# Kernel tuning notes

Measured on AMD Instinct MI355X. Metric: run time of the kernel, lower is better.

## Reference

```python
"""Hybrid decoder trunk: 2 layers of parallel head groups (differential attention | causal multi-scale pooling) + SwiGLU FFN.

Inputs:
  x          (BATCH, SEQ, D_MODEL)            residual-stream input
  norm1_g    (DEPTH, D_MODEL)                 pre-mixer RMSNorm gains
  w_in       (DEPTH, D_MODEL, IN_WIDTH)       single combined input projection [q | k | v | pool]
  lam_qk     (DEPTH, 4, DIFF_HEAD_DIM)        lambda re-parameterisation vectors (q1, k1, q2, k2)
  subln_g    (DEPTH, DIFF_V_DIM)              per-head RMSNorm gain of differential attention
  pool_w     (DEPTH, N_POOL_GROUPS, C, C)     per-group linear map of the pooling mixer
  pool_scale (DEPTH, POOL_WIDTH)              per-channel scale of the pooling mixer
  w_out      (DEPTH, MIX_WIDTH, D_MODEL)      single output projection over concatenated head groups
  norm2_g    (DEPTH, D_MODEL)                 pre-FFN RMSNorm gains
  w_gate, w_up (DEPTH, D_MODEL, D_FF); w_down (DEPTH, D_FF, D_MODEL)  SwiGLU FFN
  final_g    (D_MODEL,)                       final RMSNorm gain
Output: (BATCH, SEQ, D_MODEL)
"""
import math
import jax, jax.numpy as jnp
from jax import lax

D_MODEL = 1024
BATCH = 8
SEQ = 2048
DEPTH = 2

MIX_WIDTH = D_MODEL
ATTN_WIDTH = MIX_WIDTH // 2
POOL_WIDTH = MIX_WIDTH - ATTN_WIDTH
N_DIFF_HEADS = 4
DIFF_HEAD_DIM = ATTN_WIDTH // N_DIFF_HEADS // 2
DIFF_V_DIM = 2 * DIFF_HEAD_DIM
POOL_WINDOWS = (2, 4, 8, 16)
N_POOL_GROUPS = len(POOL_WINDOWS)
POOL_GROUP_DIM = POOL_WIDTH // N_POOL_GROUPS
IN_WIDTH = 3 * ATTN_WIDTH + POOL_WIDTH
FF_MULTIPLE = 256
D_FF = ((8 * D_MODEL + 3 * FF_MULTIPLE - 1) // (3 * FF_MULTIPLE)) * FF_MULTIPLE
Q_BLOCK = 128
NORM_EPS = 1e-5


def rms_norm(x, g):
    xf = x.astype(jnp.float32)
    y = xf * lax.rsqrt(jnp.mean(xf * xf, axis=-1, keepdims=True) + NORM_EPS)
    return (y * g.astype(jnp.float32)).astype(x.dtype)


def lambda_init(layer):
    return 0.8 - 0.6 * math.exp(-0.3 * layer)


def diff_attention(q, k, v, lam):
    """q, k: (B, S, H, 2, d); v: (B, S, H, 2d); lam: scalar f32.
    Causal (softmax(q1 k1^T) - lam * softmax(q2 k2^T)) v, swept over 128-query blocks
    against the causal key prefix. Returns (B, S, H, 2d)."""
    seq = q.shape[1]
    scale = DIFF_HEAD_DIM ** -0.5
    q1 = jnp.transpose(q[:, :, :, 0, :], (0, 2, 1, 3)) * scale
    q2 = jnp.transpose(q[:, :, :, 1, :], (0, 2, 1, 3)) * scale
    k1 = jnp.transpose(k[:, :, :, 0, :], (0, 2, 1, 3))
    k2 = jnp.transpose(k[:, :, :, 1, :], (0, 2, 1, 3))
    vh = jnp.transpose(v, (0, 2, 1, 3)).astype(jnp.float32)
    outs = []
    for blk in range(seq // Q_BLOCK):
        start = blk * Q_BLOCK
        end = start + Q_BLOCK
        mask = jnp.arange(end)[None, :] <= (start + jnp.arange(Q_BLOCK))[:, None]
        s1 = jnp.einsum('bhqd,bhkd->bhqk', q1[:, :, start:end], k1[:, :, :end]).astype(jnp.float32)
        s2 = jnp.einsum('bhqd,bhkd->bhqk', q2[:, :, start:end], k2[:, :, :end]).astype(jnp.float32)
        s1 = jnp.where(mask, s1, -jnp.inf)
        s2 = jnp.where(mask, s2, -jnp.inf)
        attn = jax.nn.softmax(s1, axis=-1) - lam * jax.nn.softmax(s2, axis=-1)
        outs.append(jnp.einsum('bhqk,bhkv->bhqv', attn, vh[:, :, :end]))
    o = jnp.concatenate(outs, axis=2)
    return jnp.transpose(o, (0, 2, 1, 3)).astype(v.dtype)


def causal_multiscale_pool(u, pool_w, pool_scale):
    """u: (B, S, POOL_WIDTH). Group g: trailing mean over POOL_WINDOWS[g] positions
    (cumulative-sum form, count clipped at the sequence start) minus the token,
    then per-group linear map; finally per-channel scale."""
    seq = u.shape[1]
    pos_count = (jnp.arange(seq) + 1)[None, :, None]
    ys = []
    for g, w in enumerate(POOL_WINDOWS):
        ug = u[..., g * POOL_GROUP_DIM:(g + 1) * POOL_GROUP_DIM].astype(jnp.float32)
        cs = jnp.cumsum(ug, axis=1)
        prev = jnp.pad(cs, ((0, 0), (w, 0), (0, 0)))[:, :seq]
        count = jnp.minimum(pos_count, w).astype(jnp.float32)
        resid = (cs - prev) / count - ug
        ys.append(jnp.einsum('bsc,cd->bsd', resid, pool_w[g].astype(jnp.float32)))
    y = jnp.concatenate(ys, axis=-1) * pool_scale.astype(jnp.float32)
    return y.astype(u.dtype)


def setup_inputs(seed: int = 0) -> dict:
    key = jax.random.key(seed)
    ks = jax.random.split(key, 14)
    f32 = jnp.float32
    def nrm(k, shape, fan_in):
        return jax.random.normal(k, shape, f32) * (fan_in ** -0.5)
    def gain(k, shape):
        return 1.0 + 0.02 * jax.random.normal(k, shape, f32)
    return {
        "x": jax.random.normal(ks[0], (BATCH, SEQ, D_MODEL), f32),
        "norm1_g": gain(ks[1], (DEPTH, D_MODEL)),
        "w_in": nrm(ks[2], (DEPTH, D_MODEL, IN_WIDTH), D_MODEL),
        "lam_qk": 0.1 * jax.random.normal(ks[3], (DEPTH, 4, DIFF_HEAD_DIM), f32),
        "subln_g": gain(ks[4], (DEPTH, DIFF_V_DIM)),
        "pool_w": nrm(ks[5], (DEPTH, N_POOL_GROUPS, POOL_GROUP_DIM, POOL_GROUP_DIM), POOL_GROUP_DIM),
        "pool_scale": gain(ks[6], (DEPTH, POOL_WIDTH)),
        "w_out": nrm(ks[7], (DEPTH, MIX_WIDTH, D_MODEL), MIX_WIDTH),
        "norm2_g": gain(ks[8], (DEPTH, D_MODEL)),
        "w_gate": nrm(ks[9], (DEPTH, D_MODEL, D_FF), D_MODEL),
        "w_up": nrm(ks[10], (DEPTH, D_MODEL, D_FF), D_MODEL),
        "w_down": nrm(ks[11], (DEPTH, D_FF, D_MODEL), D_FF),
        "final_g": gain(ks[12], (D_MODEL,)),
    }


def reference(x, norm1_g, w_in, lam_qk, subln_g, pool_w, pool_scale, w_out,
              norm2_g, w_gate, w_up, w_down, final_g):
    bsz, seq, _ = x.shape
    for layer in range(DEPTH):
        lam0 = lambda_init(layer)
        h = rms_norm(x, norm1_g[layer])
        proj = jnp.einsum('bsd,de->bse', h, w_in[layer])
        q = proj[..., :ATTN_WIDTH].reshape(bsz, seq, N_DIFF_HEADS, 2, DIFF_HEAD_DIM)
        k = proj[..., ATTN_WIDTH:2 * ATTN_WIDTH].reshape(bsz, seq, N_DIFF_HEADS, 2, DIFF_HEAD_DIM)
        v = proj[..., 2 * ATTN_WIDTH:3 * ATTN_WIDTH].reshape(bsz, seq, N_DIFF_HEADS, DIFF_V_DIM)
        u = proj[..., 3 * ATTN_WIDTH:]
        lq = lam_qk[layer].astype(jnp.float32)
        lam = (jnp.exp(jnp.sum(lq[0] * lq[1])) - jnp.exp(jnp.sum(lq[2] * lq[3])) + lam0)
        a = diff_attention(q, k, v, lam)
        a = (rms_norm(a, subln_g[layer]) * (1.0 - lam0)).reshape(bsz, seq, ATTN_WIDTH)
        p = causal_multiscale_pool(u, pool_w[layer], pool_scale[layer])
        mixed = jnp.concatenate([a, p], axis=-1)
        x = x + jnp.einsum('bse,ed->bsd', mixed, w_out[layer])
        h2 = rms_norm(x, norm2_g[layer])
        gate = jnp.einsum('bsd,df->bsf', h2, w_gate[layer])
        up = jnp.einsum('bsd,df->bsf', h2, w_up[layer])
        x = x + jnp.einsum('bsf,fd->bsd', jax.nn.silu(gate) * up, w_down[layer])
    return rms_norm(x, final_g)
```

## Files before the change

kernel.hip:

```cpp
#include <hip/hip_runtime.h>
#include <cstdio>
#include <cstdint>
#include <cmath>

constexpr int BATCH = 8, SEQ = 2048, DM = 1024, DEPTH = 2, M = BATCH * SEQ;
constexpr int NH = 4, DV = 128, ATTW = 512, INW = 2048, DFF = 2816, NGU = 2 * DFF;
constexpr float EPS = 1e-5f;
constexpr float C2 = 0.125f * 1.4426950408889634f;
constexpr float LAM0_0 = 0.2f, LAM0_1 = 0.35550906759096926f;
constexpr int NSSQ = 16;

#define MK_ONE_LAUNCH 1
#define MK_NAIVE_MASK 0u
namespace pg8 {
#define PG8_LAS __attribute__((address_space(3)))
typedef unsigned short bf16_t;
typedef short bf16x8 __attribute__((ext_vector_type(8)));
typedef float f32x4 __attribute__((ext_vector_type(4)));
typedef unsigned u32x4 __attribute__((ext_vector_type(4)));
constexpr int BM = 256, BK = 64, HALF = 128, HTB = HALF * BK * 2  , STAGE_BYTES = 8 * HTB, NXCD = 8, WGM = 8;

__host__ __device__ __forceinline__ int lds_byte(int r, int c) { const int st = (r >> 4) * 2 + (c >> 5), rr = r & 15, cc = c & 31, ob = rr * 64 + cc * 2; return st * 1024 + (ob ^ (((ob >> 9) & 1) << 5)); }
__host__ __device__ __forceinline__ void stage_rc(int b, int& R, int& C) { const int st = b / 1024, sb = b % 1024, swz = sb ^ (((sb >> 9) & 1) << 5); R = (st >> 1) * 16 + swz / 64; C = (st & 1) * 32 + (swz % 64) / 2; }
__host__ __device__ __forceinline__ int perm32(int rho) { const int n = rho >> 4, i = rho & 15; return 8 * (i >> 2) + 4 * n + (i & 3); }
// ... 6 lines not shown
    __host__ __device__ void init(int M, int N, int G_, int c_) { nM = M / BM; nN = N / BM; nwg = nM * nN; G = G_; c = c_; }
    __host__ __device__ bool next(int i, Unit& u) const {
        const long L = (long)i * G + c; if (L >= nwg) return false;
        int wgid = (int)L; { const int q = nwg / NXCD, r = nwg % NXCD, xcd = wgid % NXCD, off = wgid / NXCD; wgid = (xcd < r ? xcd * (q + 1) : r * (q + 1) + (xcd - r) * q) + off; }
        const int nig = WGM * nN, gid = wgid / nig, fm = gid * WGM, gsz = (nM - fm) < WGM ? (nM - fm) : WGM;
        u.pm = fm + ((wgid % nig) % gsz); u.pn = (wgid % nig) / gsz; return true;
    }
    __device__ __forceinline__ void a_ready(const Unit&) const {}
    __device__ __forceinline__ void done(const Unit&) const {}
};

__device__ __forceinline__ unsigned cvt_pk_bf16(float lo, float hi) { unsigned r; asm volatile("v_cvt_pk_bf16_f32 %0, %1, %2" : "=v"(r) : "v"(lo), "v"(hi)); return r; }
__device__ __forceinline__ float rstd16(const float* SSQ, int row) {
    const f32x4* p = (const f32x4*)(SSQ + (size_t)row * NSSQ); const f32x4 a = p[0], b = p[1], c = p[2], d = p[3];
    const float s = ((a[0] + a[1]) + (a[2] + a[3])) + ((b[0] + b[1]) + (b[2] + b[3])) + ((c[0] + c[1]) + (c[2] + c[3])) + ((d[0] + d[1]) + (d[2] + d[3]));
    return 1.0f / sqrtf(s * (1.0f / DM) + EPS);
}
struct EpiProj {
    static constexpr bool PERM = true, AFTER_DRAIN = false;
    bf16_t* O; const float* SSQ;
    __device__ __forceinline__ void operator()(const f32x4 (&acc)[2][2][4][2], const Unit& u, int wr, int wc, int fr, int fq) const {
        const int row0 = u.pm * BM + wr * 64 + fr, col0 = u.pn * BM + wc * 32 + 8 * fq;
        const float qs = (u.pn < 2) ? C2 : 1.0f;
#pragma unroll
        for (int ai = 0; ai < 2; ++ai)
#pragma unroll
            for (int m = 0; m < 4; ++m) { const int row = row0 + ai * HALF + m * 16; const float r = rstd16(SSQ, row) * qs; bf16_t* rowp = O + (size_t)row * INW + col0;
#pragma unroll
                for (int bj = 0; bj < 2; ++bj) { const f32x4 v0 = acc[ai][bj][m][0] * r, v1 = acc[ai][bj][m][1] * r;
                    u32x4 w; w.x = cvt_pk_bf16(v0[0], v0[1]); w.y = cvt_pk_bf16(v0[2], v0[3]); w.z = cvt_pk_bf16(v1[0], v1[1]); w.w = cvt_pk_bf16(v1[2], v1[3]);
                    *(u32x4*)(rowp + bj * HALF) = w; } }
    }
};
struct EpiSwiglu {
    static constexpr bool PERM = true, AFTER_DRAIN = false;
    bf16_t* O; const float* SSQ;
    __device__ __forceinline__ void operator()(const f32x4 (&acc)[2][2][4][2], const Unit& u, int wr, int wc, int fr, int fq) const {
        const int row0 = u.pm * BM + wr * 64 + fr, col0 = u.pn * HALF + wc * 32 + 8 * fq;
#pragma unroll
        for (int ai = 0; ai < 2; ++ai)
#pragma unroll
            for (int m = 0; m < 4; ++m) { const int row = row0 + ai * HALF + m * 16; const float r = rstd16(SSQ, row); float hv[8];
#pragma unroll
                for (int n = 0; n < 2; ++n)
#pragma unroll
                    for (int q = 0; q < 4; ++q) { const float g = acc[ai][0][m][n][q] * r, up = acc[ai][1][m][n][q] * r;
                        hv[4 * n + q] = g * __builtin_amdgcn_rcpf(1.0f + __builtin_amdgcn_exp2f(-1.4426950408889634f * g)) * up; }
                u32x4 w; w.x = cvt_pk_bf16(hv[0], hv[1]); w.y = cvt_pk_bf16(hv[2], hv[3]); w.z = cvt_pk_bf16(hv[4], hv[5]); w.w = cvt_pk_bf16(hv[6], hv[7]);
                *(u32x4*)(O + (size_t)row * DFF + col0) = w; }
    }
};
struct EpiRes {
    static constexpr bool PERM = true, AFTER_DRAIN = false;
    const float* base; float* out; bf16_t* XB; const float* gain; float* SSQ;
    __device__ __forceinline__ void operator()(const f32x4 (&acc)[2][2][4][2], const Unit& u, int wr, int wc, int fr, int fq) const {
        const int row0 = u.pm * BM + wr * 64 + fr, col0 = u.pn * BM + wc * 32 + 8 * fq;
        f32x4 gv[2][2];
#pragma unroll
        for (int bj = 0; bj < 2; ++bj)
#pragma unroll
            for (int n = 0; n < 2; ++n) gv[bj][n] = XB ? *(const f32x4*)(gain + col0 + bj * HALF + 4 * n) : (f32x4){0.f, 0.f, 0.f, 0.f};
#pragma unroll
        for (int ai = 0; ai < 2; ++ai)
#pragma unroll
            for (int m = 0; m < 4; ++m) { const int row = row0 + ai * HALF + m * 16; const size_t off = (size_t)row * DM + col0; float ss = 0.f;
#pragma unroll
                for (int bj = 0; bj < 2; ++bj) { f32x4 x0 = *(const f32x4*)(base + off + bj * HALF), x1 = *(const f32x4*)(base + off + bj * HALF + 4);
                    x0 += acc[ai][bj][m][0]; x1 += acc[ai][bj][m][1];
                    *(f32x4*)(out + off + bj * HALF) = x0; *(f32x4*)(out + off + bj * HALF + 4) = x1;
                    ss += ((x0[0] * x0[0] + x0[1] * x0[1]) + (x0[2] * x0[2] + x0[3] * x0[3])) + ((x1[0] * x1[0] + x1[1] * x1[1]) + (x1[2] * x1[2] + x1[3] * x1[3]));
                    if (XB) { const f32x4 y0 = x0 * gv[bj][0], y1 = x1 * gv[bj][1];
                        u32x4 w; w.x = cvt_pk_bf16(y0[0], y0[1]); w.y = cvt_pk_bf16(y0[2], y0[3]); w.z = cvt_pk_bf16(y1[0], y1[1]); w.w = cvt_pk_bf16(y1[2], y1[3]);
                        *(u32x4*)(XB + off + bj * HALF) = w; } }
                ss += __shfl_xor(ss, 16); ss += __shfl_xor(ss, 32);
                if (fq == 0) SSQ[(size_t)row * NSSQ + 4 * u.pn + wc] = ss;
                asm volatile("" ::: "memory"); }
    }
};

template <class Epi, class Sched, bool ALIGN_EPI = false, bool SP2 = false>
__device__ __forceinline__ void gemm_phase(PG8_LAS unsigned char* lds, const Gemm g, const Sched& S, const Epi& E) {
    int tid_o = threadIdx.x; asm volatile("" : "+v"(tid_o));
    const int tid = tid_o, wid = __builtin_amdgcn_readfirstlane(tid >> 6), lane = tid & 63, wr = wid >> 2, wc = wid & 3, fr = lane & 15, fq = lane >> 4;
    const int K = g.K, nt = K / BK;
    unsigned voffA[2], voffB[2];
#pragma unroll
    for (int i = 0; i < 2; ++i) { int R, C; stage_rc(tid * 16 + i * 8192, R, C); const int Rb = Epi::PERM ? ((R & ~31) + perm32(R & 31)) : R;
        voffA[i] = (unsigned)(R * K + C) * 2u; voffB[i] = (unsigned)(Rb * K + C) * 2u; }
    const size_t kstep = (size_t)(BK * 2);
    const size_t hstep = (size_t)HALF * K * 2;
    const size_t tstep = 2 * hstep;
    const unsigned ldsw = (unsigned)wid * 1024u;
    const int aoff = lds_byte(wr * 64 + fr, fq * 8), boff = lds_byte(wc * 32 + fr, fq * 8);
#define PG8_SA(b, h) (((b) * 2 + (h)) * HTB)
#define PG8_SB(b, h) ((4 + (b) * 2 + (h)) * HTB)
#define PG8_STAGE(bufoff, gbase, voff) do { _Pragma("unroll") for (int _i = 0; _i < 2; ++_i) \
        __builtin_amdgcn_global_load_lds((const unsigned*)((const char*)(gbase) + (voff)[_i]), (PG8_LAS unsigned*)(lds + (bufoff) + ldsw + _i * 8192), 16, 0, 0); } while (0)
#define PG8_LDA(dst, b, h) do { _Pragma("unroll") for (int m = 0; m < 4; ++m) _Pragma("unroll") for (int k = 0; k < 2; ++k) dst[m][k] = *(const PG8_LAS bf16x8*)(lds + PG8_SA(b, h) + aoff + m * 2048 + k * 1024); } while (0)
#define PG8_LDB(dst, b, h) do { _Pragma("unroll") for (int n = 0; n < 2; ++n) _Pragma("unroll") for (int k = 0; k < 2; ++k) dst[n][k] = *(const PG8_LAS bf16x8*)(lds + PG8_SB(b, h) + boff + n * 2048 + k * 1024); } while (0)
#define PG8_MMA(ai, bj, At, Bt) do { __builtin_amdgcn_s_setprio(1); _Pragma("unroll") for (int m = 0; m < 4; ++m) _Pragma("unroll") for (int n = 0; n < 2; ++n) _Pragma("unroll") for (int k = 0; k < 2; ++k) \
        acc[ai][bj][m][n] = __builtin_amdgcn_mfma_f32_16x16x32_bf16(Bt[n][k], At[m][k], acc[ai][bj][m][n], 0, 0, 0); __builtin_amdgcn_s_setprio(0); } while (0)
#define PG8_WAIT_V(n) asm volatile("s_waitcnt vmcnt(" #n ")" ::: "memory")
#define PG8_WAIT_L(n) asm volatile("s_waitcnt lgkmcnt(" #n ")" ::: "memory")
#define PG8_BAR __builtin_amdgcn_s_barrier()
#define PG8_SCHED __builtin_amdgcn_sched_barrier(0)
    Unit cur, nxt; int ui = 0;
    if (!S.next(0, cur)) return;
    f32x4 acc[2][2][4][2];
#pragma unroll
    for (int a = 0; a < 2; ++a)
#pragma unroll
        for (int b = 0; b < 2; ++b)
#pragma unroll
            for (int m = 0; m < 4; ++m)
#pragma unroll
                for (int n = 0; n < 2; ++n) acc[a][b][m][n] = (f32x4){0.f, 0.f, 0.f, 0.f};
    bf16x8 At[4][2], B0[2][2], B1[2][2];
    const char* cA = (const char*)g.A + (size_t)cur.pm * tstep; const char* cB = (const char*)g.Bt + (size_t)cur.pn * tstep;
    S.a_ready(cur);
    if constexpr (SP2) {
        PG8_STAGE(PG8_SB(0, 0), cB, voffB); PG8_STAGE(PG8_SB(0, 1), cB + hstep, voffB); PG8_STAGE(PG8_SA(0, 0), cA, voffA); PG8_STAGE(PG8_SA(0, 1), cA + hstep, voffA);
        if (wr == 1) PG8_BAR;
        PG8_WAIT_V(2); PG8_BAR;
        PG8_STAGE(PG8_SB(1, 0), cB + kstep, voffB); PG8_STAGE(PG8_SA(1, 0), cA + kstep, voffA); PG8_STAGE(PG8_SB(1, 1), cB + hstep + kstep, voffB);
        PG8_WAIT_V(6); PG8_BAR;
    } else {
        PG8_STAGE(PG8_SB(0, 0), cB, voffB); PG8_STAGE(PG8_SA(0, 0), cA, voffA); PG8_STAGE(PG8_SB(0, 1), cB + hstep, voffB); PG8_STAGE(PG8_SA(0, 1), cA + hstep, voffA);
        if (wr == 1) PG8_BAR;
        PG8_WAIT_V(4); PG8_BAR;
// ... 209 lines not shown
    asm volatile("s_waitcnt lgkmcnt(0)\n\ts_barrier" ::: "memory");
    if (c == 0) {
#pragma unroll
        for (int r = 0; r < 16; ++r) { const float rl = wsf[32 + crow(r, hi)];
#pragma unroll
            for (int db = 0; db < 4; ++db) o[db][r] = o[db][r] * rl - xch[(db * 16 + r) * 64 + lane]; }
        asm volatile("s_waitcnt lgkmcnt(0)" ::: "memory");
#pragma unroll
        for (int r = 0; r < 16; ++r)
#pragma unroll
            for (int db = 0; db < 4; ++db) xch[crow(r, hi) * 128 + db * 32 + r32] = o[db][r];
        asm volatile("s_waitcnt lgkmcnt(0)" ::: "memory");
        const int dcol = 8 * (lane & 15);
        const f32x4 g0 = *(const f32x4*)(sg + dcol), g1 = *(const f32x4*)(sg + dcol + 4);
        bf16_t* Ow = MIX + (rowbase + q0 + wq * 32) * DM + h * 128 + dcol;
#pragma unroll
        for (int i = 0; i < 8; ++i) { const int row = 4 * i + (lane >> 4);
            const f32x4 v0 = *(const DA_LAS f32x4*)(xch + row * 128 + dcol), v1 = *(const DA_LAS f32x4*)(xch + row * 128 + dcol + 4);
            float ss = ((v0[0] * v0[0] + v0[1] * v0[1]) + (v0[2] * v0[2] + v0[3] * v0[3])) + ((v1[0] * v1[0] + v1[1] * v1[1]) + (v1[2] * v1[2] + v1[3] * v1[3]));
            ss += __shfl_xor(ss, 1); ss += __shfl_xor(ss, 2); ss += __shfl_xor(ss, 4); ss += __shfl_xor(ss, 8);
            const float rs = oml0 / sqrtf(ss * (1.0f / DV) + EPS);
            const f32x4 y0 = v0 * g0 * rs, y1 = v1 * g1 * rs;
            u32x4 w; w.x = cvtpk_s(y0[0], y0[1]); w.y = cvtpk_s(y0[2], y0[3]); w.z = cvtpk_s(y1[0], y1[1]); w.w = cvtpk_s(y1[2], y1[3]);
            *(u32x4*)(Ow + (long)row * DM) = w; }
    }
    asm volatile("s_waitcnt lgkmcnt(0)\n\ts_barrier" ::: "memory");
#undef DA_DMA_TILE
#undef DA_RFL
}
template <int W> __device__ __forceinline__ void pool_rows4(const bf16_t* PROJ, bf16_t* MIX, int row0, int g, int lane) {
    const int row = row0 + (lane >> 4), c8 = g * 128 + (lane & 15) * 8, t = row & (SEQ - 1);
    const bf16_t* up = PROJ + (size_t)row * INW + 3 * ATTW + c8;
    u32x4 v[W];
#pragma unroll
    for (int i = 0; i < W; ++i) v[i] = *(const u32x4*)(up - (size_t)(i <= t ? i : t) * INW);
    float s[8];
#pragma unroll
    for (int j = 0; j < 8; ++j) s[j] = 0.f;
#pragma unroll
    for (int i = 0; i < W; ++i) { const float msk = (i <= t) ? 1.0f : 0.0f;
#pragma unroll
        for (int j = 0; j < 4; ++j) { s[2 * j] = fmaf(msk, __uint_as_float(v[i][j] << 16), s[2 * j]); s[2 * j + 1] = fmaf(msk, __uint_as_float(v[i][j] & 0xffff0000u), s[2 * j + 1]); } }
    const float rn = 1.0f / (float)((t + 1 < W) ? (t + 1) : W); u32x4 o;
#pragma unroll
    for (int j = 0; j < 4; ++j) o[j] = cvtpk_s(s[2 * j] * rn - __uint_as_float(v[0][j] << 16), s[2 * j + 1] * rn - __uint_as_float(v[0][j] & 0xffff0000u));
    *(u32x4*)(MIX + (size_t)row * DM + ATTW + c8) = o;
}
__device__ __forceinline__ void attn_pool_phase(char* lds, const bf16_t* PROJ, bf16_t* MIX, const float* lam_qk, float lam0, const float* sg, int vcu, int G) {
    const int lane = threadIdx.x & 63;
    float s1 = lam_qk[lane] * lam_qk[64 + lane], s2 = lam_qk[128 + lane] * lam_qk[192 + lane];
#pragma unroll
    for (int o = 1; o < 64; o <<= 1) { s1 += __shfl_xor(s1, o); s2 += __shfl_xor(s2, o); }
    const float lam = expf(s1) - expf(s2) + lam0;
    for (int v = vcu; v < BATCH * NH * 8; v += G) { const int bh = v >> 3, s = v & 7;
        attn_unit(bh >> 2, bh & 3, s, PROJ, MIX, lam, sg, 1.0f - lam0, lds);
        attn_unit(bh >> 2, bh & 3, 15 - s, PROJ, MIX, lam, sg, 1.0f - lam0, lds); }
    { const int wave = __builtin_amdgcn_readfirstlane((int)threadIdx.x >> 6);
      for (int it = vcu * 8 + wave; it < M; it += G * 8) { const int g = it & 3, row0 = (it >> 2) * 4;
          if (g == 0) pool_rows4<2>(PROJ, MIX, row0, 0, lane); else if (g == 1) pool_rows4<4>(PROJ, MIX, row0, 1, lane);
          else if (g == 2) pool_rows4<8>(PROJ, MIX, row0, 2, lane); else pool_rows4<16>(PROJ, MIX, row0, 3, lane); } }
}
#undef DA_WAIT_BAR
#undef DA_MFMA
}

constexpr int NWAVES = 8;
constexpr int NPHASE = 2 + 5 * DEPTH;
constexpr size_t MiB = 1u << 20;
constexpr size_t WS_CTL = 0, CTL_ZERO_BYTES = 65536;
constexpr size_t WS_W1 = 1 * MiB;
constexpr size_t WS_WO = 9 * MiB;
constexpr size_t WS_WGU = 13 * MiB;
constexpr size_t WS_WD = 35 * MiB;
constexpr size_t WS_SSQ = 46 * MiB;
constexpr size_t WS_XB = 48 * MiB;
constexpr size_t WS_PROJ = 80 * MiB;
constexpr size_t WS_MIX = 144 * MiB;
constexpr size_t WS_H = 80 * MiB;
constexpr size_t WS_END = 176 * MiB;
static_assert(WS_H + (size_t)M * DFF * 2 <= WS_END && WS_MIX + (size_t)M * DM * 2 <= WS_END && WS_SSQ + (size_t)M * NSSQ * 4 <= WS_XB, "ws map");
constexpr int CW_BAR = 1024;
constexpr int RING_OFF = 0, RING_BYTES = 131072;
constexpr int LDSCTL_OFF = RING_BYTES, MISC_OFF = LDSCTL_OFF + 320;
constexpr int LDS_BYTES = 147456;
static_assert(MISC_OFF + 128 <= LDS_BYTES && dattn::LDS_BYTES <= RING_BYTES && pg8::STAGE_BYTES <= RING_BYTES, "LDS map");

#define GAS __attribute__((address_space(1)))
#define LAS __attribute__((address_space(3)))
typedef unsigned short bf16;
typedef unsigned v4u __attribute__((ext_vector_type(4)));
typedef unsigned v2u __attribute__((ext_vector_type(2)));
typedef float f32x4 __attribute__((ext_vector_type(4)));
typedef short bf16x8 __attribute__((ext_vector_type(8)));
typedef GAS unsigned gu32;
#define RLX_AGENT __ATOMIC_RELAXED, __HIP_MEMORY_SCOPE_AGENT
#define LDS_WAIT() asm volatile("s_waitcnt lgkmcnt(0)" ::: "memory")
__device__ __forceinline__ unsigned f2bf(float f) { unsigned u = __builtin_bit_cast(unsigned, f); return (u + 0x7fffu + ((u >> 16) & 1u)) >> 16; }
__device__ __forceinline__ unsigned pk2(float lo, float hi) { return f2bf(lo) | (f2bf(hi) << 16); }
__device__ __forceinline__ float bf2f(bf16 b) { return __builtin_bit_cast(float, (unsigned)b << 16); }

#define XB_TMO      128
#define XB_XCNT(j)  (256  + 64 * (j))
#define XB_XSUB(j)  (1280 + 64 * (j))
#define XB_XGEN(j)  (2304 + 64 * (j))
#define XB_TOP      3328
#define XB_TOPGEN   3392
#define XCD_BAR_WORDS 3456
#define XB_SPIN_CAP (1u << 18)

// ... 11 lines not shown
__device__ __forceinline__ XcdBarrier xcd_barrier_post(unsigned* bar, volatile LAS unsigned* st) {
    XcdBarrier b; b.bar = bar; b.x = xb_xcc_id(); b.st = st;
    if (threadIdx.x == 0) (void)xb_add(&bar[XB_XCNT(b.x)], 1u);
    return b;
}
__device__ __forceinline__ void xcd_barrier_complete(unsigned* bar, unsigned x, unsigned& nloc, unsigned& nx) {
    const unsigned G = gridDim.x * gridDim.y * gridDim.z;
    unsigned sum, cnt, mine, sp = 0u;
    for (;;) {
        sum = 0u; cnt = 0u; mine = 0u;
#pragma unroll
        for (unsigned j = 0; j < 16; ++j) { const unsigned c = xb_ld(&bar[XB_XCNT(j)]); sum += c; cnt += (c > 0u) ? 1u : 0u; mine = (j == x) ? c : mine; }
        if (sum == G) break;
        __builtin_amdgcn_s_sleep(1);
        if ((++sp & 255u) == 0u) { if (xb_ld(&bar[XB_TMO])) break; if (sp > XB_SPIN_CAP) { atomicAdd(&bar[XB_TMO], 1u); break; } }
    }
    nloc = mine > 0u ? mine : 1u; nx = cnt > 0u ? cnt : 1u;
}

__device__ __forceinline__ void xcd_barrier(const XcdBarrier& b) {
    asm volatile("s_waitcnt vmcnt(0)" ::: "memory");
    __syncthreads();
    if (threadIdx.x == 0) {
        unsigned* bar = b.bar;
        __builtin_amdgcn_s_waitcnt(0);
        unsigned nloc = b.st[0], nx = b.st[1];
        if (nloc == 0u) { xcd_barrier_complete(bar, b.x, nloc, nx); b.st[0] = nloc; b.st[1] = nx; }
        const unsigned old = xb_add(&bar[XB_XSUB(b.x)], 1u);
        const unsigned gen = old / nloc;
        if (old + 1u == (gen + 1u) * nloc) {
            __builtin_amdgcn_fence(__ATOMIC_RELEASE, "agent");
            asm volatile("s_waitcnt vmcnt(0)" ::: "memory");
            const unsigned og = xb_add(&bar[XB_TOP], 1u);
            const unsigned tg = og / nx;
            if (og + 1u == (tg + 1u) * nx) xb_add(&bar[XB_TOPGEN], 1u);
            else XB_SPIN(xb_ld(&bar[XB_TOPGEN]) == tg, bar);
            __builtin_amdgcn_fence(__ATOMIC_ACQUIRE, "agent");
            xb_add(&bar[XB_XGEN(b.x)], 1u);
            asm volatile("s_waitcnt vmcnt(0)" ::: "memory");
        } else {
            XB_SPIN(xb_ld(&bar[XB_XGEN(b.x)]) == gen, bar);
            __builtin_amdgcn_fence(__ATOMIC_ACQUIRE, "agent");
            asm volatile("s_waitcnt vmcnt(0)" ::: "memory");
        }
    }
    __syncthreads();
}

__device__ __forceinline__ float wave_sum(float v) {
#pragma unroll
    for (int o = 1; o < 64; o <<= 1) v += __shfl_xor(v, o);
    return v;
}
__device__ __forceinline__ void transpose_item(const float* W, int N, bf16* WT, int ldk, int k0, int n0, int rbase, LAS float* scr, int lane) {
    f32x4 t[8];
#pragma unroll
    for (int i = 0; i < 8; ++i) t[i] = *(const GAS f32x4*)(W + (size_t)(k0 + 8 * i + (lane >> 3)) * N + n0 + 4 * (lane & 7));
#pragma unroll
    for (int i = 0; i < 8; ++i) { LAS float* d = scr + (8 * i + (lane >> 3)) * 33 + 4 * (lane & 7); d[0] = t[i][0]; d[1] = t[i][1]; d[2] = t[i][2]; d[3] = t[i][3]; }
    LDS_WAIT(); asm volatile("" ::: "memory");
    const int c = lane & 7;
#pragma unroll
    for (int j = 0; j < 4; ++j) { const int n = (lane >> 3) + 8 * j; const LAS float* s = scr + (8 * c) * 33 + n;
        v4u o; o.x = pk2(s[0 * 33], s[1 * 33]); o.y = pk2(s[2 * 33], s[3 * 33]); o.z = pk2(s[4 * 33], s[5 * 33]); o.w = pk2(s[6 * 33], s[7 * 33]);
        *(GAS v4u*)(WT + (size_t)(rbase + n) * ldk + k0 + 8 * c) = o; }
    LDS_WAIT(); asm volatile("" ::: "memory");
}
struct Ptrs {
    const float *x, *norm1_g, *w_in, *lam_qk, *subln_g, *pool_w, *pool_scale, *w_out, *norm2_g, *w_gate, *w_up, *w_down, *final_g;
    float* out; bf16 *W1, *WO, *WGU, *WD, *XB, *PROJ, *MIX, *H; float* SSQ;
};
__device__ __forceinline__ void p0_prologue(const Ptrs& P, LAS unsigned char* lds, int vcu, int G, int wave, int lane) {
    LAS float* scr = (LAS float*)(lds + RING_OFF + wave * 16384);
    const int gw = vcu * NWAVES + wave, NGW = G * NWAVES;
    constexpr int I_IN = (DM / 64) * (INW / 32), I_OUT = (ATTW / 64) * (DM / 32), I_G = (DM / 64) * (DFF / 32), I_D = (DFF / 64) * (DM / 32), I_LAYER = I_IN + I_OUT + 2 * I_G + I_D;
    for (int it = gw; it < DEPTH * I_LAYER; it += NGW) {
        const int l = it / I_LAYER; int r = it % I_LAYER;
        if (r < I_IN) { const int nb = INW / 32; transpose_item(P.w_in + (size_t)l * DM * INW, INW, P.W1 + (size_t)l * INW * DM, DM, 64 * (r / nb), 32 * (r % nb), 32 * (r % nb), scr, lane); continue; } r -= I_IN;
        if (r < I_OUT) { const int nb = DM / 32; transpose_item(P.w_out + (size_t)l * DM * DM, DM, P.WO + (size_t)l * DM * DM, DM, 64 * (r / nb), 32 * (r % nb), 32 * (r % nb), scr, lane); continue; } r -= I_OUT;
        if (r < 2 * I_G) { const int up = r >= I_G; if (up) r -= I_G; const int nb = DFF / 32, n0 = 32 * (r % nb);
            transpose_item((up ? P.w_up : P.w_gate) + (size_t)l * DM * DFF, DFF, P.WGU + (size_t)l * NGU * DM, DM, 64 * (r / nb), n0, 256 * (n0 / 128) + (n0 % 128) + 128 * up, scr, lane); continue; } r -= 2 * I_G;
        { const int nb = DM / 32; transpose_item(P.w_down + (size_t)l * DFF * DM, DM, P.WD + (size_t)l * DM * DFF, DFF, 64 * (r / nb), 32 * (r % nb), 32 * (r % nb), scr, lane); }
    }
    for (int it = gw; it < DEPTH * 4 * 16 * 16; it += NGW) {
        const int l = it >> 10, g = (it >> 8) & 3, c0 = ((it >> 4) & 15) * 8, n = (it & 15) * 64 + lane;
        typedef const __attribute__((address_space(4))) float* cfp;
        cfp pw = (cfp)(P.pool_w + (size_t)l * 4 * 128 * 128 + ((size_t)g * 128 + c0) * 128); cfp sc = (cfp)(P.pool_scale + l * 512 + 128 * g);
        const GAS float* wo = (const GAS float*)(P.w_out + (size_t)l * DM * DM + (size_t)(512 + 128 * g) * DM + n);
        float acc[8];
#pragma unroll
        for (int j = 0; j < 8; ++j) acc[j] = 0.f;
#pragma unroll 16
        for (int d = 0; d < 128; ++d) { const float w = wo[(size_t)d * DM] * sc[d];
#pragma unroll
            for (int j = 0; j < 8; ++j) acc[j] = fmaf(pw[j * 128 + d], w, acc[j]); }
        v4u o; o.x = pk2(acc[0], acc[1]); o.y = pk2(acc[2], acc[3]); o.z = pk2(acc[4], acc[5]); o.w = pk2(acc[6], acc[7]);
        *(GAS v4u*)(P.WO + (size_t)l * DM * DM + (size_t)n * DM + 512 + 128 * g + c0) = o;
    }
    for (int row = gw; row < M; row += NGW) {
        const GAS f32x4* xr = (const GAS f32x4*)(P.x + (size_t)row * DM) + lane; const GAS f32x4* gr = (const GAS f32x4*)P.norm1_g + lane; float s = 0.f;
#pragma unroll
        for (int j = 0; j < 4; ++j) { const f32x4 v = xr[64 * j], gg = gr[64 * j]; s += (v.x * v.x + v.y * v.y) + (v.z * v.z + v.w * v.w);
            v2u o; o.x = pk2(v.x * gg.x, v.y * gg.y); o.y = pk2(v.z * gg.z, v.w * gg.w); *((GAS v2u*)(P.XB + (size_t)row * DM) + lane + 64 * j) = o; }
        s = wave_sum(s);
        if (lane < 4) *((GAS f32x4*)(P.SSQ + (size_t)row * NSSQ) + lane) = (f32x4){lane == 0 ? s : 0.f, 0.f, 0.f, 0.f};
    }
}
__device__ __forceinline__ void final_norm(float* outp, const float* fg, int vcu, int G, int wave, int lane) {
    const int gw = vcu * NWAVES + wave, NGW = G * NWAVES;
    for (int row = gw; row < M; row += NGW) {
        GAS f32x4* xr = (GAS f32x4*)(outp + (size_t)row * DM) + lane; const GAS f32x4* gr = (const GAS f32x4*)fg + lane;
        f32x4 v[4]; float s = 0.f;
#pragma unroll
        for (int j = 0; j < 4; ++j) { v[j] = xr[64 * j]; s += (v[j].x * v[j].x + v[j].y * v[j].y) + (v[j].z * v[j].z + v[j].w * v[j].w); }
        const float r = 1.0f / sqrtf(wave_sum(s) * (1.0f / DM) + EPS);
#pragma unroll
        for (int j = 0; j < 4; ++j) xr[64 * j] = v[j] * r * gr[64 * j];
    }
}

struct Args { const float* in[13]; float* out; unsigned char* ws; int ph_lo, ph_hi; };
typedef const __attribute__((address_space(4))) Args* kargs_t;
#define KARGS(A_) kargs_t A_ = (kargs_t)__builtin_amdgcn_kernarg_segment_ptr(); asm volatile("" : "+s"(A_))
__device__ __forceinline__ void fill_ptrs(Ptrs& P, kargs_t A) {
    unsigned char* ws = A->ws;
    P.x = A->in[0]; P.norm1_g = A->in[1]; P.w_in = A->in[2]; P.lam_qk = A->in[3]; P.subln_g = A->in[4]; P.pool_w = A->in[5]; P.pool_scale = A->in[6]; P.w_out = A->in[7];
    P.norm2_g = A->in[8]; P.w_gate = A->in[9]; P.w_up = A->in[10]; P.w_down = A->in[11]; P.final_g = A->in[12]; P.out = A->out;
    P.W1 = (bf16*)(ws + WS_W1); P.WO = (bf16*)(ws + WS_WO); P.WGU = (bf16*)(ws + WS_WGU); P.WD = (bf16*)(ws + WS_WD); P.XB = (bf16*)(ws + WS_XB);
    P.PROJ = (bf16*)(ws + WS_PROJ); P.MIX = (bf16*)(ws + WS_MIX); P.H = (bf16*)(ws + WS_H); P.SSQ = (float*)(ws + WS_SSQ);
}
__global__ void __launch_bounds__(NWAVES * 64, 2) mk_fwd(Args args) {
    extern __shared__ __attribute__((aligned(16))) unsigned char lds_raw[];
    LAS unsigned char* lds = (LAS unsigned char*)lds_raw;
    volatile LAS unsigned* MISC = (volatile LAS unsigned*)(lds + MISC_OFF);
    const int tid = threadIdx.x, lane = tid & 63, wave = __builtin_amdgcn_readfirstlane(tid >> 6);
    const int G = gridDim.x; const int bx = blockIdx.x; const int vcu = (G % 8 == 0) ? (bx % 8) * (G / 8) + bx / 8 : bx;
    for (int u = tid; u < (LDS_BYTES - LDSCTL_OFF) / 4; u += NWAVES * 64) ((LAS unsigned*)(lds + LDSCTL_OFF))[u] = 0u;
    __syncthreads();
    const int lo = args.ph_lo, hi = args.ph_hi;
    XcdBarrier bar; bar.bar = (unsigned*)(args.ws + WS_CTL) + CW_BAR; bar.x = 0; bar.st = nullptr;
    if (hi - lo > 1) bar = xcd_barrier_post((unsigned*)(args.ws + WS_CTL) + CW_BAR, MISC + 8);
#ifndef MK_EN
#define MK_EN 0xffu
#endif
#define IN(k) (lo <= (k) && (k) < hi)
#define SEAM(k) do { if (IN(k) && IN((k) + 1)) xcd_barrier(bar); } while (0)

    if (IN(0) && (MK_EN & 1u)) { KARGS(A); Ptrs P; fill_ptrs(P, A); p0_prologue(P, lds, vcu, G, wave, lane); SEAM(0); }

    for (int l = 0; l < DEPTH; ++l) {
        const int pb = 1 + 5 * l;
        if (IN(pb) && (MK_EN & 2u)) {
            KARGS(A); unsigned char* ws = A->ws;
            pg8::Gemm g{(const bf16*)(ws + WS_XB), (const bf16*)(ws + WS_W1) + (size_t)l * INW * DM, M, INW, DM}; pg8::StaticOrder S; S.init(M, INW, G, bx);
            pg8::EpiProj E{(bf16*)(ws + WS_PROJ), (const float*)(ws + WS_SSQ)};
            pg8::gemm_phase<pg8::EpiProj, pg8::StaticOrder, true, true>(lds + RING_OFF, g, S, E);
            SEAM(pb);
        }
        if (IN(pb + 1) && (MK_EN & 4u)) {
            KARGS(A); unsigned char* ws = A->ws;
            dattn::attn_pool_phase((char*)lds_raw + RING_OFF, (const bf16*)(ws + WS_PROJ), (bf16*)(ws + WS_MIX), A->in[3] + l * 256, l == 0 ? LAM0_0 : LAM0_1, A->in[4] + l * DV, vcu, G);
            SEAM(pb + 1);
        }
        if (IN(pb + 2) && (MK_EN & 8u)) {
            KARGS(A); unsigned char* ws = A->ws; float* out = A->out;
            pg8::Gemm g{(const bf16*)(ws + WS_MIX), (const bf16*)(ws + WS_WO) + (size_t)l * DM * DM, M, DM, DM}; pg8::StaticOrder S; S.init(M, DM, G, bx);
            pg8::EpiRes E{l == 0 ? A->in[0] : out, out, (bf16*)(ws + WS_XB), A->in[8] + l * DM, (float*)(ws + WS_SSQ)};
            pg8::gemm_phase<pg8::EpiRes, pg8::StaticOrder, true, true>(lds + RING_OFF, g, S, E);
            SEAM(pb + 2);
        }
        if (IN(pb + 3) && (MK_EN & 16u)) {
            KARGS(A); unsigned char* ws = A->ws;
            pg8::Gemm g{(const bf16*)(ws + WS_XB), (const bf16*)(ws + WS_WGU) + (size_t)l * NGU * DM, M, NGU, DM}; pg8::StaticOrder S; S.init(M, NGU, G, bx);
            pg8::EpiSwiglu E{(bf16*)(ws + WS_H), (const float*)(ws + WS_SSQ)};
            pg8::gemm_phase<pg8::EpiSwiglu, pg8::StaticOrder, true, true>(lds + RING_OFF, g, S, E);
            SEAM(pb + 3);
        }
        if (IN(pb + 4) && (MK_EN & 32u)) {
            KARGS(A); unsigned char* ws = A->ws; float* out = A->out;
            pg8::Gemm g{(const bf16*)(ws + WS_H), (const bf16*)(ws + WS_WD) + (size_t)l * DM * DFF, M, DM, DFF}; pg8::StaticOrder S; S.init(M, DM, G, bx);
            pg8::EpiRes E{out, out, (l + 1 < DEPTH) ? (bf16*)(ws + WS_XB) : nullptr, A->in[1] + (l + 1 < DEPTH ? (l + 1) * DM : 0), (float*)(ws + WS_SSQ)};
            pg8::gemm_phase<pg8::EpiRes, pg8::StaticOrder, true, true>(lds + RING_OFF, g, S, E);
            SEAM(pb + 4);
        }
    }
    if (IN(NPHASE - 1) && (MK_EN & 64u)) { KARGS(A); final_norm(A->out, A->in[12], vcu, G, wave, lane); }
#undef IN
#undef SEAM
}

#ifndef MK_ONE_LAUNCH
#define MK_ONE_LAUNCH 1
#endif
#ifndef MK_NAIVE_MASK
#define MK_NAIVE_MASK 0u
#endif
#if !MK_ONE_LAUNCH
constexpr size_t WS_LAM = 47 * MiB;
__global__ void __launch_bounds__(256) k_transpose(const float* __restrict__ W, int K, int N, bf16* __restrict__ WT, int ldk, int row_off, int mode) {
    __shared__ float scr_all[4][64 * 33];
    const int wave = threadIdx.x >> 6, lane = threadIdx.x & 63;
    float* scr = scr_all[wave];
    const int nblk = N / 32, nitems = (K / 64) * nblk;
    for (int item = blockIdx.x * 4 + wave; item < nitems; item += gridDim.x * 4) {
        const int kb = item / nblk, nb = item % nblk, k0 = 64 * kb, n0 = 32 * nb;
        for (int i = 0; i < 32; ++i) { const int kk = 2 * i + (lane >> 5); scr[kk * 33 + (lane & 31)] = W[(size_t)(k0 + kk) * N + n0 + (lane & 31)]; }
        __builtin_amdgcn_wave_barrier(); asm volatile("s_waitcnt lgkmcnt(0)" ::: "memory");
        const int c = lane & 7;
        const int rbase = (mode == 1) ? (256 * (n0 / 128) + (n0 % 128) + row_off) : (row_off + n0);
        for (int j = 0; j < 4; ++j) { const int n = (lane >> 3) + 8 * j; const float* s = scr + (8 * c) * 33 + n;
            uint4 o; o.x = pk2(s[0 * 33], s[1 * 33]); o.y = pk2(s[2 * 33], s[3 * 33]); o.z = pk2(s[4 * 33], s[5 * 33]); o.w = pk2(s[6 * 33], s[7 * 33]);
            *(uint4*)(WT + (size_t)(rbase + n) * ldk + k0 + 8 * c) = o; }
        asm volatile("s_waitcnt lgkmcnt(0)" ::: "memory"); __builtin_amdgcn_wave_barrier();
    }
}
__global__ void __launch_bounds__(256) k_fold_pool(const float* __restrict__ pool_w, const float* __restrict__ scale, const float* __restrict__ w_out, bf16* __restrict__ WoT) {
    const int idx = blockIdx.x * 256 + threadIdx.x;
    const int n = idx & 1023, gc = idx >> 10, g = gc >> 7, c = gc & 127;
    const float* pw = pool_w + ((size_t)g * 128 + c) * 128; const float* sc = scale + 128 * g; const float* wo = w_out + (size_t)(512 + 128 * g) * DM + n;
    float acc = 0.f;
    for (int d = 0; d < 128; ++d) acc = fmaf(pw[d] * sc[d], wo[(size_t)d * DM], acc);
    WoT[(size_t)n * DM + 512 + gc] = (bf16)f2bf(acc);
}
__global__ void k_lambda(const float* __restrict__ lam_qk, float* __restrict__ lam_out) {
    const int l = threadIdx.x; if (l >= DEPTH) return;
    const float* q = lam_qk + l * 256; float s1 = 0.f, s2 = 0.f;
    for (int i = 0; i < 64; ++i) { s1 += q[i] * q[64 + i]; s2 += q[128 + i] * q[192 + i]; }
    lam_out[l] = expf(s1) - expf(s2) + (l == 0 ? LAM0_0 : LAM0_1);
}
__global__ void __launch_bounds__(256) k_prep_x(const float* __restrict__ x, const float* __restrict__ g, bf16* __restrict__ XB, float* __restrict__ SSQ) {
    const int row = blockIdx.x * 4 + (threadIdx.x >> 6), lane = threadIdx.x & 63;
    const f32x4* xr = (const f32x4*)(x + (size_t)row * DM) + lane; const f32x4* gr = (const f32x4*)g + lane;
    float s = 0.f;
    for (int j = 0; j < 4; ++j) { const f32x4 v = xr[64 * j], gg = gr[64 * j]; s += (v.x * v.x + v.y * v.y) + (v.z * v.z + v.w * v.w);
// ... 169 lines not shown
```

Baseline: 1.099 ms.

## Keep residual stream in bf16 and fold RMSNorm gains into weights

Between sublayers the residual stream now lives in the bf16 XB buffer rather than the fp32 output. The residual epilogues read and write bf16, and fp32 is written only after the last down projection. The norm1 and norm2 gains are multiplied into the transposed w_in and w_gate/w_up weights during the prologue, so epilogues and the prologue no longer apply per-column gains. This cuts fp32 residual traffic and epilogue work, at the cost of extra rounding error from carrying the residual in bf16. It also adds repetition macros for timing experiments (default 1), a non-unrolled attention unit loop, and a compiler memory barrier only on every other row group.

```diff
diff --git a/kernel.hip b/kernel.hip
--- a/kernel.hip
+++ b/kernel.hip
@@ -82,29 +82,27 @@
 };
 struct EpiRes {
     static constexpr bool PERM = true, AFTER_DRAIN = false;
-    const float* base; float* out; bf16_t* XB; const float* gain; float* SSQ;
+    const float* basef; bf16_t* XS; float* outf; float* SSQ;
     __device__ __forceinline__ void operator()(const f32x4 (&acc)[2][2][4][2], const Unit& u, int wr, int wc, int fr, int fq) const {
         const int row0 = u.pm * BM + wr * 64 + fr, col0 = u.pn * BM + wc * 32 + 8 * fq;
-        f32x4 gv[2][2];
-#pragma unroll
-        for (int bj = 0; bj < 2; ++bj)
-#pragma unroll
-            for (int n = 0; n < 2; ++n) gv[bj][n] = XB ? *(const f32x4*)(gain + col0 + bj * HALF + 4 * n) : (f32x4){0.f, 0.f, 0.f, 0.f};
 #pragma unroll
         for (int ai = 0; ai < 2; ++ai)
 #pragma unroll
             for (int m = 0; m < 4; ++m) { const int row = row0 + ai * HALF + m * 16; const size_t off = (size_t)row * DM + col0; float ss = 0.f;
 #pragma unroll
-                for (int bj = 0; bj < 2; ++bj) { f32x4 x0 = *(const f32x4*)(base + off + bj * HALF), x1 = *(const f32x4*)(base + off + bj * HALF + 4);
+                for (int bj = 0; bj < 2; ++bj) { f32x4 x0, x1;
+                    if (basef) { x0 = *(const f32x4*)(basef + off + bj * HALF); x1 = *(const f32x4*)(basef + off + bj * HALF + 4); }
+                    else { const u32x4 b = *(const u32x4*)(XS + off + bj * HALF);
+                        x0 = (f32x4){__uint_as_float(b.x << 16), __uint_as_float(b.x & 0xffff0000u), __uint_as_float(b.y << 16), __uint_as_float(b.y & 0xffff0000u)};
+                        x1 = (f32x4){__uint_as_float(b.z << 16), __uint_as_float(b.z & 0xffff0000u), __uint_as_float(b.w << 16), __uint_as_float(b.w & 0xffff0000u)}; }
                     x0 += acc[ai][bj][m][0]; x1 += acc[ai][bj][m][1];
-                    *(f32x4*)(out + off + bj * HALF) = x0; *(f32x4*)(out + off + bj * HALF + 4) = x1;
                     ss += ((x0[0] * x0[0] + x0[1] * x0[1]) + (x0[2] * x0[2] + x0[3] * x0[3])) + ((x1[0] * x1[0] + x1[1] * x1[1]) + (x1[2] * x1[2] + x1[3] * x1[3]));
-                    if (XB) { const f32x4 y0 = x0 * gv[bj][0], y1 = x1 * gv[bj][1];
-                        u32x4 w; w.x = cvt_pk_bf16(y0[0], y0[1]); w.y = cvt_pk_bf16(y0[2], y0[3]); w.z = cvt_pk_bf16(y1[0], y1[1]); w.w = cvt_pk_bf16(y1[2], y1[3]);
-                        *(u32x4*)(XB + off + bj * HALF) = w; } }
+                    if (outf) { *(f32x4*)(outf + off + bj * HALF) = x0; *(f32x4*)(outf + off + bj * HALF + 4) = x1; }
+                    else { u32x4 w; w.x = cvt_pk_bf16(x0[0], x0[1]); w.y = cvt_pk_bf16(x0[2], x0[3]); w.z = cvt_pk_bf16(x1[0], x1[1]); w.w = cvt_pk_bf16(x1[2], x1[3]);
+                        *(u32x4*)(XS + off + bj * HALF) = w; } }
                 ss += __shfl_xor(ss, 16); ss += __shfl_xor(ss, 32);
                 if (fq == 0) SSQ[(size_t)row * NSSQ + 4 * u.pn + wc] = ss;
-                asm volatile("" ::: "memory"); }
+                if (m & 1) asm volatile("" ::: "memory"); }
     }
 };
 
@@ -420,9 +418,17 @@
 #pragma unroll
     for (int o = 1; o < 64; o <<= 1) { s1 += __shfl_xor(s1, o); s2 += __shfl_xor(s2, o); }
     const float lam = expf(s1) - expf(s2) + lam0;
+#ifndef MK_ATT_REP
+#define MK_ATT_REP 1
+#endif
+#ifndef MK_POOL_REP
+#define MK_POOL_REP 1
+#endif
+    for (int rep = 0; rep < MK_ATT_REP; ++rep)
     for (int v = vcu; v < BATCH * NH * 8; v += G) { const int bh = v >> 3, s = v & 7;
-        attn_unit(bh >> 2, bh & 3, s, PROJ, MIX, lam, sg, 1.0f - lam0, lds);
-        attn_unit(bh >> 2, bh & 3, 15 - s, PROJ, MIX, lam, sg, 1.0f - lam0, lds); }
+#pragma unroll 1
+        for (int u = 0; u < 2; ++u) attn_unit(bh >> 2, bh & 3, u ? 15 - s : s, PROJ, MIX, lam, sg, 1.0f - lam0, lds); }
+    for (int rep = 0; rep < MK_POOL_REP; ++rep)
     { const int wave = __builtin_amdgcn_readfirstlane((int)threadIdx.x >> 6);
       for (int it = vcu * 8 + wave; it < M; it += G * 8) { const int g = it & 3, row0 = (it >> 2) * 4;
           if (g == 0) pool_rows4<2>(PROJ, MIX, row0, 0, lane); else if (g == 1) pool_rows4<4>(PROJ, MIX, row0, 1, lane);
@@ -540,10 +546,13 @@
     for (int o = 1; o < 64; o <<= 1) v += __shfl_xor(v, o);
     return v;
 }
-__device__ __forceinline__ void transpose_item(const float* W, int N, bf16* WT, int ldk, int k0, int n0, int rbase, LAS float* scr, int lane) {
+__device__ __forceinline__ void transpose_item(const float* W, int N, bf16* WT, int ldk, int k0, int n0, int rbase, const float* gain, LAS float* scr, int lane) {
     f32x4 t[8];
 #pragma unroll
     for (int i = 0; i < 8; ++i) t[i] = *(const GAS f32x4*)(W + (size_t)(k0 + 8 * i + (lane >> 3)) * N + n0 + 4 * (lane & 7));
+    if (gain) {
+#pragma unroll
+        for (int i = 0; i < 8; ++i) t[i] *= gain[k0 + 8 * i + (lane >> 3)]; }
 #pragma unroll
     for (int i = 0; i < 8; ++i) { LAS float* d = scr + (8 * i + (lane >> 3)) * 33 + 4 * (lane & 7); d[0] = t[i][0]; d[1] = t[i][1]; d[2] = t[i][2]; d[3] = t[i][3]; }
     LDS_WAIT(); asm volatile("" ::: "memory");
@@ -564,11 +573,11 @@
     constexpr int I_IN = (DM / 64) * (INW / 32), I_OUT = (ATTW / 64) * (DM / 32), I_G = (DM / 64) * (DFF / 32), I_D = (DFF / 64) * (DM / 32), I_LAYER = I_IN + I_OUT + 2 * I_G + I_D;
     for (int it = gw; it < DEPTH * I_LAYER; it += NGW) {
         const int l = it / I_LAYER; int r = it % I_LAYER;
-        if (r < I_IN) { const int nb = INW / 32; transpose_item(P.w_in + (size_t)l * DM * INW, INW, P.W1 + (size_t)l * INW * DM, DM, 64 * (r / nb), 32 * (r % nb), 32 * (r % nb), scr, lane); continue; } r -= I_IN;
-        if (r < I_OUT) { const int nb = DM / 32; transpose_item(P.w_out + (size_t)l * DM * DM, DM, P.WO + (size_t)l * DM * DM, DM, 64 * (r / nb), 32 * (r % nb), 32 * (r % nb), scr, lane); continue; } r -= I_OUT;
+        if (r < I_IN) { const int nb = INW / 32; transpose_item(P.w_in + (size_t)l * DM * INW, INW, P.W1 + (size_t)l * INW * DM, DM, 64 * (r / nb), 32 * (r % nb), 32 * (r % nb), P.norm1_g + l * DM, scr, lane); continue; } r -= I_IN;
+        if (r < I_OUT) { const int nb = DM / 32; transpose_item(P.w_out + (size_t)l * DM * DM, DM, P.WO + (size_t)l * DM * DM, DM, 64 * (r / nb), 32 * (r % nb), 32 * (r % nb), nullptr, scr, lane); continue; } r -= I_OUT;
         if (r < 2 * I_G) { const int up = r >= I_G; if (up) r -= I_G; const int nb = DFF / 32, n0 = 32 * (r % nb);
-            transpose_item((up ? P.w_up : P.w_gate) + (size_t)l * DM * DFF, DFF, P.WGU + (size_t)l * NGU * DM, DM, 64 * (r / nb), n0, 256 * (n0 / 128) + (n0 % 128) + 128 * up, scr, lane); continue; } r -= 2 * I_G;
-        { const int nb = DM / 32; transpose_item(P.w_down + (size_t)l * DFF * DM, DM, P.WD + (size_t)l * DM * DFF, DFF, 64 * (r / nb), 32 * (r % nb), 32 * (r % nb), scr, lane); }
+            transpose_item((up ? P.w_up : P.w_gate) + (size_t)l * DM * DFF, DFF, P.WGU + (size_t)l * NGU * DM, DM, 64 * (r / nb), n0, 256 * (n0 / 128) + (n0 % 128) + 128 * up, P.norm2_g + l * DM, scr, lane); continue; } r -= 2 * I_G;
+        { const int nb = DM / 32; transpose_item(P.w_down + (size_t)l * DFF * DM, DM, P.WD + (size_t)l * DM * DFF, DFF, 64 * (r / nb), 32 * (r % nb), 32 * (r % nb), nullptr, scr, lane); }
     }
     for (int it = gw; it < DEPTH * 4 * 16 * 16; it += NGW) {
         const int l = it >> 10, g = (it >> 8) & 3, c0 = ((it >> 4) & 15) * 8, n = (it & 15) * 64 + lane;
@@ -586,10 +595,10 @@
         *(GAS v4u*)(P.WO + (size_t)l * DM * DM + (size_t)n * DM + 512 + 128 * g + c0) = o;
     }
     for (int row = gw; row < M; row += NGW) {
-        const GAS f32x4* xr = (const GAS f32x4*)(P.x + (size_t)row * DM) + lane; const GAS f32x4* gr = (const GAS f32x4*)P.norm1_g + lane; float s = 0.f;
-#pragma unroll
-        for (int j = 0; j < 4; ++j) { const f32x4 v = xr[64 * j], gg = gr[64 * j]; s += (v.x * v.x + v.y * v.y) + (v.z * v.z + v.w * v.w);
-            v2u o; o.x = pk2(v.x * gg.x, v.y * gg.y); o.y = pk2(v.z * gg.z, v.w * gg.w); *((GAS v2u*)(P.XB + (size_t)row * DM) + lane + 64 * j) = o; }
+        const GAS f32x4* xr = (const GAS f32x4*)(P.x + (size_t)row * DM) + lane; float s = 0.f;
+#pragma unroll
+        for (int j = 0; j < 4; ++j) { const f32x4 v = xr[64 * j]; s += (v.x * v.x + v.y * v.y) + (v.z * v.z + v.w * v.w);
+            v2u o; o.x = pk2(v.x, v.y); o.y = pk2(v.z, v.w); *((GAS v2u*)(P.XB + (size_t)row * DM) + lane + 64 * j) = o; }
         s = wave_sum(s);
         if (lane < 4) *((GAS f32x4*)(P.SSQ + (size_t)row * NSSQ) + lane) = (f32x4){lane == 0 ? s : 0.f, 0.f, 0.f, 0.f};
     }
@@ -651,9 +660,9 @@
             SEAM(pb + 1);
         }
         if (IN(pb + 2) && (MK_EN & 8u)) {
-            KARGS(A); unsigned char* ws = A->ws; float* out = A->out;
+            KARGS(A); unsigned char* ws = A->ws;
             pg8::Gemm g{(const bf16*)(ws + WS_MIX), (const bf16*)(ws + WS_WO) + (size_t)l * DM * DM, M, DM, DM}; pg8::StaticOrder S; S.init(M, DM, G, bx);
-            pg8::EpiRes E{l == 0 ? A->in[0] : out, out, (bf16*)(ws + WS_XB), A->in[8] + l * DM, (float*)(ws + WS_SSQ)};
+            pg8::EpiRes E{l == 0 ? A->in[0] : nullptr, (bf16*)(ws + WS_XB), nullptr, (float*)(ws + WS_SSQ)};
             pg8::gemm_phase<pg8::EpiRes, pg8::StaticOrder, true, true>(lds + RING_OFF, g, S, E);
             SEAM(pb + 2);
         }
@@ -667,7 +676,7 @@
         if (IN(pb + 4) && (MK_EN & 32u)) {
             KARGS(A); unsigned char* ws = A->ws; float* out = A->out;
             pg8::Gemm g{(const bf16*)(ws + WS_H), (const bf16*)(ws + WS_WD) + (size_t)l * DM * DFF, M, DM, DFF}; pg8::StaticOrder S; S.init(M, DM, G, bx);
-            pg8::EpiRes E{out, out, (l + 1 < DEPTH) ? (bf16*)(ws + WS_XB) : nullptr, A->in[1] + (l + 1 < DEPTH ? (l + 1) * DM : 0), (float*)(ws + WS_SSQ)};
+            pg8::EpiRes E{nullptr, (bf16*)(ws + WS_XB), (l + 1 < DEPTH) ? nullptr : out, (float*)(ws + WS_SSQ)};
             pg8::gemm_phase<pg8::EpiRes, pg8::StaticOrder, true, true>(lds + RING_OFF, g, S, E);
             SEAM(pb + 4);
         }
```

Result: faster. 1.037 ms (-5.7%).
